# Performance work log

Measured on AMD Instinct MI355X. Metric: run time of the kernel, lower is better.

The kernel has to match this reference:

```python
import math
import jax
import jax.numpy as jnp
from jax import lax

D_MODEL = 2048
BATCH = 2
SEQ = 4096
DEPTH = 4
DEC_BATCH = 32
DEC_SEQ = 8
PAST_LEN = 16384

MIX_W = D_MODEL // 2
N_BRANCH = 3
GLA_HEADS = 4
GLA_DK = MIX_W // 2 // GLA_HEADS
GLA_DV = MIX_W // GLA_HEADS
GLA_RANK = 16
GLA_TAU = 16.0
GLA_CHUNK = 64
SWA_HEADS = 16
SWA_KV = 2
SWA_HD = MIX_W // SWA_HEADS
SWA_GROUP = SWA_HEADS // SWA_KV
WINDOW = 128
SWA_BLOCK = 128
N_BUCKETS = 32
MAX_DIST = 128
CONV_W = 3
N_MEM = 256
X_HEADS = 4
X_HD = 128
D_FF = ((8 * D_MODEL // 3 + 127) // 128) * 128
EPS = 1e-6
SPLIT_SIZES = (GLA_HEADS * GLA_DK, GLA_HEADS * GLA_DK, MIX_W, MIX_W, GLA_RANK,
               SWA_HEADS * SWA_HD, SWA_KV * SWA_HD, SWA_KV * SWA_HD,
               MIX_W, MIX_W, MIX_W, N_BRANCH * D_MODEL)
N_IN = sum(SPLIT_SIZES)


def rmsnorm(x, g):
    xf = x.astype(jnp.float32)
    y = xf * lax.rsqrt(jnp.mean(xf * xf, axis=-1, keepdims=True) + EPS)
    return (y * g.astype(jnp.float32)).astype(x.dtype)


def split_columns(z):
    idx, acc = [], 0
    for s in SPLIT_SIZES[:-1]:
        acc += s
        idx.append(acc)
    return jnp.split(z, idx, axis=-1)


def causal_dwconv(u, prev, w):
    T = u.shape[1]
    up = jnp.concatenate([prev.astype(u.dtype), u], axis=1)
    out = up[:, 0:T] * w[0]
    for j in range(1, CONV_W):
        out = out + up[:, j:j + T] * w[j]
    return out, up[:, T:]


def t5_bucket(dist):
    n = jnp.maximum(dist, 0)
    max_exact = N_BUCKETS // 2
    nf = jnp.maximum(n, 1).astype(jnp.float32)
    large = max_exact + (jnp.log(nf / max_exact) / math.log(MAX_DIST / max_exact)
                         * (N_BUCKETS - max_exact)).astype(jnp.int32)
    large = jnp.minimum(large, N_BUCKETS - 1)
    return jnp.where(n < max_exact, n, large)


def gla_chunked(q, k, v, lg, s0):
    B, T, H, _ = q.shape
    L = min(GLA_CHUNK, T)
    nc = -(-T // L)
    pad = nc * L - T

    def chunks(a):
        a = a.astype(jnp.float32)
        if pad:
            a = jnp.pad(a, ((0, 0), (0, pad), (0, 0), (0, 0)))
        return a.reshape(B, nc, L, H, a.shape[-1]).transpose(1, 0, 3, 2, 4)

    causal = jnp.tril(jnp.ones((L, L), dtype=bool))[:, :, None]

    def step(S, inp):
        qc, kc, vc, gc = inp
        b = jnp.cumsum(gc, axis=2)
        o = jnp.einsum('bhtd,bhdv->bhtv', qc * jnp.exp(b), S)
        decay = jnp.exp(jnp.where(causal, b[:, :, :, None, :] - b[:, :, None, :, :], -jnp.inf))
        a = jnp.einsum('bhtd,bhsd,bhtsd->bhts', qc, kc, decay)
        o = o + jnp.einsum('bhts,bhsv->bhtv', a, vc)
        b_end = b[:, :, -1:, :]
        S = (jnp.exp(b_end[:, :, 0, :, None]) * S
             + jnp.einsum('bhsd,bhsv->bhdv', kc * jnp.exp(b_end - b), vc))
        return S, o

    S, o = lax.scan(step, s0.astype(jnp.float32), (chunks(q), chunks(k), chunks(v), chunks(lg)))
    o = o.transpose(1, 0, 3, 2, 4).reshape(B, nc * L, H, -1)[:, :T]
    return o.astype(v.dtype), S.astype(s0.dtype)


def sink_attention(q, k, v, dist, valid, sinks, rel_bias):
    s = jnp.einsum('bnqkgd,bnskd->bnkgqs', q, k).astype(jnp.float32) * (SWA_HD ** -0.5)
    bias = rel_bias[t5_bucket(dist)].astype(jnp.float32)
    bias = bias.reshape(dist.shape + (SWA_KV, SWA_GROUP)).transpose(2, 3, 0, 1)
    s = jnp.where(valid[None, :, None, None], s + bias, -jnp.inf)
    sink = sinks.astype(jnp.float32).reshape(SWA_KV, SWA_GROUP)[:, :, None, None]
    m = jnp.maximum(jnp.max(s, axis=-1, keepdims=True), sink)
    p = jnp.exp(s - m)
    p = p / (jnp.sum(p, axis=-1, keepdims=True) + jnp.exp(sink - m))
    return jnp.einsum('bnkgqs,bnskd->bnqkgd', p.astype(v.dtype), v)


def swa_prompt(q, k, v, sinks, rel_bias):
    B, T = q.shape[:2]
    nb = T // SWA_BLOCK
    qb = q.reshape(B, nb, SWA_BLOCK, SWA_KV, SWA_GROUP, SWA_HD)

    def band(a):
        prev = jnp.concatenate([jnp.zeros_like(a[:, :SWA_BLOCK]), a[:, :T - SWA_BLOCK]], axis=1)
        return jnp.concatenate([prev.reshape(B, nb, SWA_BLOCK, SWA_KV, SWA_HD),
                                a.reshape(B, nb, SWA_BLOCK, SWA_KV, SWA_HD)], axis=2)

    i = jnp.arange(SWA_BLOCK)[:, None]
    j = jnp.arange(2 * SWA_BLOCK)[None, :]
    dist = SWA_BLOCK + i - j
    kpos = (jnp.arange(nb)[:, None, None] - 1) * SWA_BLOCK + j[None]
    valid = ((dist >= 0) & (dist <= WINDOW))[None] & (kpos >= 0)
    o = sink_attention(qb, band(k), band(v), dist, valid, sinks, rel_bias)
    return o.reshape(B, T, MIX_W), k[:, T - WINDOW:], v[:, T - WINDOW:]


def swa_sample(q, k, v, k_buf, v_buf, sinks, rel_bias):
    B, T = q.shape[:2]
    W = k_buf.shape[1]
    kc = jnp.concatenate([k_buf.astype(k.dtype), k], axis=1)
    vc = jnp.concatenate([v_buf.astype(v.dtype), v], axis=1)
    dist = W + jnp.arange(T)[:, None] - jnp.arange(W + T)[None, :]
    valid = ((dist >= 0) & (dist <= WINDOW))[None]
    o = sink_attention(q.reshape(B, 1, T, SWA_KV, SWA_GROUP, SWA_HD), kc[:, None], vc[:, None],
                       dist, valid, sinks, rel_bias)
    return o.reshape(B, T, MIX_W), kc[:, T:], vc[:, T:]


def parallel_mixers(h, w, rel_bias, gla_s0, swa_buf, conv_prev):
    B, T, _ = h.shape
    gq, gk, gv, gr, glr, sq, sk, sv, cb, cc, ch, gates = split_columns(h @ w['w_in'])
    lg = jax.nn.log_sigmoid((glr @ w['gla_gate_up'] + w['gla_gate_b']).astype(jnp.float32)) / GLA_TAU
    o, gla_S = gla_chunked(gq.reshape(B, T, GLA_HEADS, GLA_DK) * (GLA_DK ** -0.5),
                           gk.reshape(B, T, GLA_HEADS, GLA_DK),
                           gv.reshape(B, T, GLA_HEADS, GLA_DV),
                           lg.reshape(B, T, GLA_HEADS, GLA_DK), gla_s0)
    br_a = rmsnorm(o, w['gla_norm']).reshape(B, T, MIX_W) * jax.nn.silu(gr)
    sq = sq.reshape(B, T, SWA_KV, SWA_GROUP, SWA_HD)
    sk = sk.reshape(B, T, SWA_KV, SWA_HD)
    sv = sv.reshape(B, T, SWA_KV, SWA_HD)
    if swa_buf is None:
        br_b, kb, vb = swa_prompt(sq, sk, sv, w['swa_sinks'], rel_bias)
    else:
        br_b, kb, vb = swa_sample(sq, sk, sv, swa_buf[0], swa_buf[1], w['swa_sinks'], rel_bias)
    u, conv_buf = causal_dwconv(cc * ch, conv_prev, w['conv_w'])
    br_c = cb * u
    g = jax.nn.sigmoid(gates).reshape(B, T, N_BRANCH, D_MODEL)
    wb = w['w_branch']
    merged = (g[:, :, 0] * (br_a @ wb[0]) + g[:, :, 1] * (br_b @ wb[1]) + g[:, :, 2] * (br_c @ wb[2]))
    return merged @ w['w_out'], (gla_S, kb, vb, conv_buf)


def cross_attention(h, mem_k, mem_v, wq, wo):
    B, T, _ = h.shape
    q = (h @ wq).reshape(B, T, X_HEADS, X_HD)
    s = jnp.einsum('bthd,bmhd->bhtm', q, mem_k.astype(q.dtype)).astype(jnp.float32) * (X_HD ** -0.5)
    p = jax.nn.softmax(s, axis=-1).astype(h.dtype)
    o = jnp.einsum('bhtm,bmhd->bthd', p, mem_v.astype(h.dtype)).reshape(B, T, X_HEADS * X_HD)
    return o @ wo


def conv_ffn(h, w_up, cw, cbias, w_down, prev):
    u, g = jnp.split(h @ w_up, 2, axis=-1)
    gc, buf = causal_dwconv(g, prev, cw)
    return (jax.nn.silu(gc + cbias) * u) @ w_down, buf


def trunk_layer(x, w, rel_bias, gla_s0, swa_buf, conv_prev, ffn_prev, mem_k, mem_v):
    mix, (gla_S, kb, vb, conv_buf) = parallel_mixers(rmsnorm(x, w['norm_mix']), w, rel_bias,
                                                      gla_s0, swa_buf, conv_prev)
    x = x + mix
    x = x + cross_attention(rmsnorm(x, w['norm_x']), mem_k, mem_v, w['wx_q'], w['wx_o'])
    f, ffn_buf = conv_ffn(rmsnorm(x, w['norm_ffn']), w['ffn_up'], w['ffn_conv_w'], w['ffn_conv_b'],
                          w['ffn_down'], ffn_prev)
    return x + f, (gla_S, kb, vb, conv_buf, ffn_buf)


def setup_inputs(seed: int = 0) -> dict:
    key = jax.random.key(seed)
    ks = jax.random.split(key, 40)
    f32 = jnp.float32

    def nrm(k, shape, scale):
        return jax.random.normal(k, shape, f32) * scale

    def gain(k, shape):
        return 1.0 + 0.01 * jax.random.normal(k, shape, f32)

    W = min(WINDOW, PAST_LEN)
    return {
        'x_prompt': nrm(ks[0], (BATCH, SEQ, D_MODEL), 1.0),
        'x_sample': nrm(ks[1], (DEC_BATCH, DEC_SEQ, D_MODEL), 1.0),
        'state_gla': nrm(ks[2], (DEPTH, DEC_BATCH, GLA_HEADS, GLA_DK, GLA_DV), 1.0),
        'cache_swa_k': nrm(ks[3], (DEPTH, DEC_BATCH, W, SWA_KV, SWA_HD), 1.0),
        'cache_swa_v': nrm(ks[4], (DEPTH, DEC_BATCH, W, SWA_KV, SWA_HD), 1.0),
        'state_conv': nrm(ks[5], (DEPTH, DEC_BATCH, CONV_W - 1, MIX_W), 1.0),
        'state_ffn': nrm(ks[6], (DEPTH, DEC_BATCH, CONV_W - 1, D_FF), 1.0),
        'cache_mem_k': nrm(ks[7], (DEPTH, DEC_BATCH, N_MEM, X_HEADS, X_HD), 1.0),
        'cache_mem_v': nrm(ks[8], (DEPTH, DEC_BATCH, N_MEM, X_HEADS, X_HD), 1.0),
        'mem_prompt': nrm(ks[9], (BATCH, N_MEM, D_MODEL), 1.0),
        'norm_mix': gain(ks[10], (DEPTH, D_MODEL)),
        'w_in': nrm(ks[11], (DEPTH, D_MODEL, N_IN), D_MODEL ** -0.5),
        'gla_gate_up': nrm(ks[12], (DEPTH, GLA_RANK, GLA_HEADS * GLA_DK), GLA_RANK ** -0.5),
        'gla_gate_b': nrm(ks[13], (DEPTH, GLA_HEADS * GLA_DK), 0.1),
        'gla_norm': gain(ks[14], (DEPTH, GLA_DV)),
        'swa_sinks': nrm(ks[15], (DEPTH, SWA_HEADS), 0.5),
        'rel_bias': nrm(ks[16], (N_BUCKETS, SWA_HEADS), 0.5),
        'conv_w': nrm(ks[17], (DEPTH, CONV_W, MIX_W), CONV_W ** -0.5),
        'w_branch': nrm(ks[18], (DEPTH, N_BRANCH, MIX_W, D_MODEL), MIX_W ** -0.5),
        'w_out': nrm(ks[19], (DEPTH, D_MODEL, D_MODEL), D_MODEL ** -0.5),
        'norm_x': gain(ks[20], (DEPTH, D_MODEL)),
        'wx_q': nrm(ks[21], (DEPTH, D_MODEL, X_HEADS * X_HD), D_MODEL ** -0.5),
        'wx_k': nrm(ks[22], (DEPTH, D_MODEL, X_HEADS * X_HD), D_MODEL ** -0.5),
        'wx_v': nrm(ks[23], (DEPTH, D_MODEL, X_HEADS * X_HD), D_MODEL ** -0.5),
        'wx_o': nrm(ks[24], (DEPTH, X_HEADS * X_HD, D_MODEL), (X_HEADS * X_HD) ** -0.5),
        'norm_ffn': gain(ks[25], (DEPTH, D_MODEL)),
        'ffn_up': nrm(ks[26], (DEPTH, D_MODEL, 2 * D_FF), D_MODEL ** -0.5),
        'ffn_conv_w': nrm(ks[27], (DEPTH, CONV_W, D_FF), CONV_W ** -0.5),
        'ffn_conv_b': nrm(ks[28], (DEPTH, D_FF), 0.01),
        'ffn_down': nrm(ks[29], (DEPTH, D_FF, D_MODEL), D_FF ** -0.5),
        'norm_final': gain(ks[30], (D_MODEL,)),
    }

# ... rest of the reference not shown
```

## Files before the change

### kernel.hip

```cpp
#include <hip/hip_runtime.h>
#include <cstdio>
#include <cstdint>
#include <cmath>
#define MK_PER_PHASE 0
namespace pg8 {
#define PG8_LAS __attribute__((address_space(3)))
typedef unsigned short bf16_t;
typedef short bf16x8 __attribute__((ext_vector_type(8)));
typedef float f32x4 __attribute__((ext_vector_type(4)));
typedef unsigned u32x4 __attribute__((ext_vector_type(4)));
constexpr int BM = 256, BK = 64, HALF = 128, HTB = HALF * BK * 2  , STAGE_BYTES = 8 * HTB, NXCD = 8, WGM = 8;

__host__ __device__ __forceinline__ int lds_byte(int r, int c) { const int st = (r >> 4) * 2 + (c >> 5), rr = r & 15, cc = c & 31, ob = rr * 64 + cc * 2; return st * 1024 + (ob ^ (((ob >> 9) & 1) << 5)); }
__host__ __device__ __forceinline__ void stage_rc(int b, int& R, int& C) { const int st = b / 1024, sb = b % 1024, swz = sb ^ (((sb >> 9) & 1) << 5); R = (st >> 1) * 16 + swz / 64; C = (st & 1) * 32 + (swz % 64) / 2; }
__host__ __device__ __forceinline__ int perm32(int rho) { const int n = rho >> 4, i = rho & 15; return 8 * (i >> 2) + 4 * n + (i & 3); }

struct Unit { int pm, pn; };
struct Gemm { const bf16_t* A; const bf16_t* Bt; int M, N, K; };

struct StaticOrder {
    int nM, nN, nwg, G, c;
    __host__ __device__ void init(int M, int N, int G_, int c_) { nM = M / BM; nN = N / BM; nwg = nM * nN; G = G_; c = c_; }
    __host__ __device__ bool next(int i, Unit& u) const {
        const long L = (long)i * G + c; if (L >= nwg) return false;
// ... 232 lines not shown
                for (int m = 0; m < 4; ++m)
#pragma unroll
                    for (int n = 0; n < 2; ++n) acc[a][b][m][n] = (f32x4){0.f, 0.f, 0.f, 0.f};
        cur = nxt; cA = nA; cB = nB; ++ui;
        if constexpr (ALIGN_EPI) { if (wr == 1) PG8_BAR; }
    }
    PG8_WAIT_V(0);
    if constexpr (!ALIGN_EPI) { if (wr == 0) PG8_BAR; }
    PG8_BAR;
    if constexpr (Epi::AFTER_DRAIN) { E.fused(acc, cur, wr, wc, fr, fq, lds, wid, lane); S.done(cur); }
#undef PG8_SA
#undef PG8_SB
#undef PG8_STAGE
#undef PG8_LDA
#undef PG8_LDB
#undef PG8_MMA
#undef PG8_WAIT_V
#undef PG8_WAIT_L
#undef PG8_BAR
#undef PG8_SCHED
}
}

constexpr int NWAVES = 8, NTHR = 512;
constexpr int DM = 2048, SEQ = 4096, NBP = 2, DEPTH = 4, NBS = 32, TS = 8;
constexpr int MP = NBP * SEQ, MS = NBS * TS, M = MP + MS;
constexpr int MIXW = 1024, GH = 4, GDK = 128, GDV = 256, GRANK = 16;
constexpr int SH = 16, SKV = 2, SHD = 64, WIN = 128;
constexpr int NMEM = 256, XH = 4, XHD = 128, XW = XH * XHD;
constexpr int DFF = 5504, NIN = 13584, NINP = 13824;
constexpr float EPS = 1e-6f;
constexpr int ZC_GQ = 0, ZC_GK = 512, ZC_GV = 1024, ZC_GR = 2048, ZC_SQ = 3072, ZC_SK = 4096, ZC_SV = 4224, ZC_CB = 4352, ZC_CC = 5376, ZC_CH = 6400, ZC_GATE = 7424, ZC_GLR = 13568;
static_assert(ZC_GATE % 256 == 0 && ZC_GLR % 256 == 0 && ZC_GLR + 16 == NIN && NINP % 256 == 0, "z layout");
constexpr size_t O_YP = 0, O_YS = O_YP + (size_t)MP * DM, O_GLAP = O_YS + (size_t)MS * DM, O_GLAS = O_GLAP + (size_t)DEPTH * NBP * GH * GDK * GDV,
                 O_SKP = O_GLAS + (size_t)DEPTH * NBS * GH * GDK * GDV, O_SVP = O_SKP + (size_t)DEPTH * NBP * WIN * SKV * SHD, O_SKS = O_SVP + (size_t)DEPTH * NBP * WIN * SKV * SHD,
                 O_SVS = O_SKS + (size_t)DEPTH * NBS * WIN * SKV * SHD, O_CONVP = O_SVS + (size_t)DEPTH * NBS * WIN * SKV * SHD, O_CONVS = O_CONVP + (size_t)DEPTH * NBP * 2 * MIXW,
                 O_FFNP = O_CONVS + (size_t)DEPTH * NBS * 2 * MIXW, O_FFNS = O_FFNP + (size_t)DEPTH * NBP * 2 * DFF, O_MKP = O_FFNS + (size_t)DEPTH * NBS * 2 * DFF,
                 O_MVP = O_MKP + (size_t)DEPTH * NBP * NMEM * XW, O_END = O_MVP + (size_t)DEPTH * NBP * NMEM * XW;
static_assert(O_END == 43456512, "output size");
enum { I_XP = 0, I_XS, I_SGLA, I_CSK, I_CSV, I_SCONV, I_SFFN, I_CMK, I_CMV, I_MEMP, I_NMIX, I_WIN, I_GUP, I_GB, I_GNORM, I_SINK, I_RELB, I_CONVW, I_WBR, I_WOUT, I_NX, I_WXQ, I_WXK, I_WXV, I_WXO,
       I_NFFN, I_FUP, I_FCW, I_FCB, I_FDN, I_NFIN, N_INPUTS };
static_assert(N_INPUTS == 31, "inputs");

constexpr size_t MiB = 1u << 20;
constexpr size_t al1m(size_t x) { return (x + MiB - 1) / MiB * MiB; }
constexpr size_t WS_CTL = 0, CTL_ZERO_BYTES = 1 * MiB;
constexpr size_t SZ_WIN = (size_t)NINP * DM * 2, SZ_WBR = (size_t)3 * DM * MIXW * 2, SZ_WOUT = (size_t)DM * DM * 2, SZ_WXQ = (size_t)XW * DM * 2, SZ_WXKV = (size_t)2 * XW * DM * 2,
                 SZ_WXO = (size_t)DM * XW * 2, SZ_WUP = (size_t)2 * DFF * DM * 2, SZ_WDN = (size_t)DM * DFF * 2;
constexpr size_t WS_WIN = 2 * MiB, WS_WBR = al1m(WS_WIN + DEPTH * SZ_WIN), WS_WOUT = al1m(WS_WBR + DEPTH * SZ_WBR), WS_WXQ = al1m(WS_WOUT + DEPTH * SZ_WOUT),
                 WS_WXKV = al1m(WS_WXQ + DEPTH * SZ_WXQ), WS_WXO = al1m(WS_WXKV + DEPTH * SZ_WXKV), WS_WUP = al1m(WS_WXO + DEPTH * SZ_WXO), WS_WDN = al1m(WS_WUP + DEPTH * SZ_WUP);
constexpr size_t WS_X = al1m(WS_WDN + DEPTH * SZ_WDN), WS_XB = al1m(WS_X + (size_t)M * DM * 4), WS_SSQ = al1m(WS_XB + (size_t)M * DM * 2), WS_Z = al1m(WS_SSQ + (size_t)M * 32 * 4),
                 WS_BR = al1m(WS_Z + (size_t)M * NINP * 2), WS_MG = al1m(WS_BR + (size_t)3 * M * MIXW * 2), WS_XQ = al1m(WS_MG + (size_t)M * DM * 2), WS_XO = al1m(WS_XQ + (size_t)M * XW * 2),
                 WS_UG = al1m(WS_XO + (size_t)M * XW * 2), WS_ACT = al1m(WS_UG + (size_t)M * 2 * DFF * 2), WS_MEMB = al1m(WS_ACT + (size_t)M * DFF * 2), WS_MEMKV = al1m(WS_MEMB + (size_t)NBP * NMEM * DM * 2),
                 WS_GLAU = al1m(WS_MEMKV + (size_t)DEPTH * NBP * NMEM * 2 * XW * 2), WS_GLAD = al1m(WS_GLAU + (size_t)512 * GDK * GDV * 4), WS_END = al1m(WS_GLAD + (size_t)512 * GDK * 4);
constexpr size_t PROBE_OFF = WS_END - WS_X, WS_END2 = WS_END + (WS_Z - WS_X);
constexpr int CW_TMO = 0, CW_CODE = 1, CW_BAR = 4096;

constexpr int RING_OFF = 0, RING_BYTES = 131072;
constexpr int LDSCTL_OFF = 146944, MISC_OFF = LDSCTL_OFF + 320;
constexpr int LDS_BYTES = 147456;
static_assert(MISC_OFF + 128 <= LDS_BYTES && LDSCTL_OFF >= RING_BYTES, "LDS map");

#define GAS __attribute__((address_space(1)))
#define LAS __attribute__((address_space(3)))
typedef unsigned short bf16;
typedef unsigned v4u __attribute__((ext_vector_type(4)));
typedef unsigned v2u __attribute__((ext_vector_type(2)));
typedef float f32x4 __attribute__((ext_vector_type(4)));
typedef float f32x2 __attribute__((ext_vector_type(2)));
typedef GAS unsigned gu32;
#define RLX_AGENT __ATOMIC_RELAXED, __HIP_MEMORY_SCOPE_AGENT
#define LDS_WAIT() asm volatile("s_waitcnt lgkmcnt(0)" ::: "memory")
#define VM_WAIT() asm volatile("s_waitcnt vmcnt(0)" ::: "memory")
__device__ __forceinline__ float bflo(unsigned w) { return __uint_as_float(w << 16); }
__device__ __forceinline__ float bfhi(unsigned w) { return __uint_as_float(w & 0xffff0000u); }
__device__ __forceinline__ float bf1(bf16 h) { return __uint_as_float(((unsigned)h) << 16); }
__device__ __forceinline__ unsigned pk2(float lo, float hi) { return pg8::cvt_pk_bf16(lo, hi); }
__device__ __forceinline__ void unpack8(const v4u w, float (&f)[8]) { f[0] = bflo(w.x); f[1] = bfhi(w.x); f[2] = bflo(w.y); f[3] = bfhi(w.y); f[4] = bflo(w.z); f[5] = bfhi(w.z); f[6] = bflo(w.w); f[7] = bfhi(w.w); }
__device__ __forceinline__ v4u pack8(const float (&f)[8]) { v4u w; w.x = pk2(f[0], f[1]); w.y = pk2(f[2], f[3]); w.z = pk2(f[4], f[5]); w.w = pk2(f[6], f[7]); return w; }
__device__ __forceinline__ float sigm(float v) { return 1.0f / (1.0f + __expf(-v)); }
__device__ __forceinline__ float wave_sum(float v) {
#pragma unroll
    for (int o = 1; o < 64; o <<= 1) v += __shfl_xor(v, o);
    return v;
}
#define XB_TMO      128
#define XB_XCNT(j)  (256  + 64 * (j))
#define XB_XSUB(j)  (1280 + 64 * (j))
#define XB_XGEN(j)  (2304 + 64 * (j))
#define XB_TOP      3328
#define XB_TOPGEN   3392
#define XCD_BAR_WORDS 3456
#define XB_SPIN_CAP (1u << 18)

__device__ __forceinline__ unsigned xb_ld(unsigned* p)              { return __hip_atomic_load(p, __ATOMIC_RELAXED, __HIP_MEMORY_SCOPE_AGENT); }
__device__ __forceinline__ unsigned xb_add(unsigned* p, unsigned v) { return __hip_atomic_fetch_add(p, v, __ATOMIC_RELAXED, __HIP_MEMORY_SCOPE_AGENT); }
__device__ __forceinline__ unsigned xb_xcc_id() { return (unsigned)__builtin_amdgcn_s_getreg((3 << 11) | 20) & 0xFu; }
#define XB_SPIN(cond, bar) do { unsigned _sp = 0; while (cond) { __builtin_amdgcn_s_sleep(1); \
    if ((++_sp & 255u) == 0u) { if (xb_ld(&(bar)[XB_TMO])) break; if (_sp > XB_SPIN_CAP) { atomicAdd(&(bar)[XB_TMO], 1u); break; } } } } while (0)

struct XcdBarrier {
    unsigned* bar; unsigned x; unsigned wv;
    volatile LAS unsigned* st;
};

__device__ __forceinline__ unsigned xb_lane() { return __builtin_amdgcn_mbcnt_hi(~0u, __builtin_amdgcn_mbcnt_lo(~0u, 0u)); }
__device__ __forceinline__ XcdBarrier xcd_barrier_post(unsigned* bar, volatile LAS unsigned* st, unsigned wv) {
// ... 256 lines not shown
}

__device__ __forceinline__ void conv_phase(const Args& A, Frame& F0, int l) {
    unsigned char* const ws_ = (unsigned char*)(GAS unsigned char*)karg64<KA_WS>();
    float* const out_ = (float*)(GAS float*)karg64<KA_OUT>();
    const float* const in_I_CONVW = (const float*)(const GAS float*)karg64<8 * I_CONVW>();
    const float* const in_I_SCONV = (const float*)(const GAS float*)karg64<8 * I_SCONV>();
    Frame F = F0; LAUNDER(F);
    const float* cw = in_I_CONVW + (size_t)l * 3 * MIXW; const bf16* Z = (const bf16*)(ws_ + WS_Z); bf16* BRC = (bf16*)(ws_ + WS_BR) + (size_t)2 * M * MIXW;
#pragma unroll 1
    for (int idx = F.vcu * NTHR + F.tid; idx < (M / 8) * (MIXW / 8); idx += F.G * NTHR) {
        const int row0 = (idx >> 7) * 8, c = (idx & 127) * 8; const bool smp = row0 >= MP; const int b = smp ? (row0 - MP) >> 3 : row0 >> 12, t0 = smp ? 0 : (row0 & (SEQ - 1));
        v4u cc[10], ch[10], cbv[8];
#pragma unroll
        for (int k = 0; k < 10; ++k) { cc[k] = (v4u){0u, 0u, 0u, 0u}; ch[k] = cc[k];
            if (k >= 2 || t0 > 0) { const bf16* zr = Z + (size_t)(row0 + k - 2) * NINP + c; cc[k] = *(const v4u*)(zr + ZC_CC); ch[k] = *(const v4u*)(zr + ZC_CH); } }
#pragma unroll
        for (int k = 0; k < 8; ++k) cbv[k] = *(const v4u*)(Z + (size_t)(row0 + k) * NINP + ZC_CB + c);
        float w0[8], w1[8], w2[8];
#pragma unroll
        for (int i = 0; i < 8; ++i) { w0[i] = cw[c + i]; w1[i] = cw[MIXW + c + i]; w2[i] = cw[2 * MIXW + c + i]; }
        float u2[8], u1[8], u0[8];
        { float a[8], d[8]; unpack8(cc[0], a); unpack8(ch[0], d);
#pragma unroll
          for (int i = 0; i < 8; ++i) u2[i] = a[i] * d[i];
          unpack8(cc[1], a); unpack8(ch[1], d);
#pragma unroll
          for (int i = 0; i < 8; ++i) u1[i] = a[i] * d[i]; }
        if (smp) { const float* sp = in_I_SCONV + (((size_t)l * NBS + b) * 2) * MIXW + c; const f32x4 a0 = *(const f32x4*)sp, a1 = *(const f32x4*)(sp + 4), b0 = *(const f32x4*)(sp + MIXW), b1 = *(const f32x4*)(sp + MIXW + 4);
#pragma unroll
            for (int i = 0; i < 4; ++i) { u2[i] = a0[i]; u2[4 + i] = a1[i]; u1[i] = b0[i]; u1[4 + i] = b1[i]; } }
#pragma unroll
        for (int k = 0; k < 8; ++k) { float a[8], d[8], cbf[8], o[8]; unpack8(cc[k + 2], a); unpack8(ch[k + 2], d); unpack8(cbv[k], cbf);
#pragma unroll
            for (int i = 0; i < 8; ++i) { u0[i] = a[i] * d[i]; o[i] = cbf[i] * (w0[i] * u2[i] + w1[i] * u1[i] + w2[i] * u0[i]); }
            *(v4u*)(BRC + (size_t)(row0 + k) * MIXW + c) = pack8(o);
            if (k >= 6 && (smp || t0 == SEQ - 8)) { float* dst = out_ + (smp ? O_CONVS + (((size_t)l * NBS + b) * 2 + (k - 6)) * MIXW : O_CONVP + (((size_t)l * NBP + b) * 2 + (k - 6)) * MIXW) + c;
                *(f32x4*)dst = (f32x4){u0[0], u0[1], u0[2], u0[3]}; *(f32x4*)(dst + 4) = (f32x4){u0[4], u0[5], u0[6], u0[7]}; }
#pragma unroll
            for (int i = 0; i < 8; ++i) { u2[i] = u1[i]; u1[i] = u0[i]; } }
    }
}

__device__ __forceinline__ void gla_stage_wg(const Args& A, Frame& F, int l, int h, LAS float* wgs) {
    const float* const in_I_GB = (const float*)(const GAS float*)karg64<8 * I_GB>();
    const float* const in_I_GUP = (const float*)(const GAS float*)karg64<8 * I_GUP>();
    for (int i = F.tid; i < 16 * 128; i += NTHR) wgs[i] = in_I_GUP[(size_t)l * GRANK * 512 + (i >> 7) * 512 + h * 128 + (i & 127)];
    if (F.tid < 128) wgs[2048 + F.tid] = in_I_GB[l * 512 + h * 128 + F.tid];
}
__device__ __forceinline__ float gla_lg(const float (&gl)[16], LAS const float* wgs, int d) {
    float zg = wgs[2048 + d];
#pragma unroll
    for (int r = 0; r < 16; ++r) zg += gl[r] * wgs[r * 128 + d];
    return (fminf(zg, 0.f) - log1pf(__expf(-fabsf(zg)))) * (1.0f / 16.0f);
}
__device__ __forceinline__ void load_glr(const bf16* zr, float (&gl)[16]) {
    float a[8], b[8]; unpack8(*(const v4u*)zr, a); unpack8(*(const v4u*)(zr + 8), b);
#pragma unroll
    for (int i = 0; i < 8; ++i) { gl[i] = a[i]; gl[8 + i] = b[i]; }
}
__device__ __forceinline__ void gla_chunk_b(const Args& A, Frame& F, int l, int row0, int h, LAS float* bl, LAS float* wgs) {
    unsigned char* const ws_ = (unsigned char*)(GAS unsigned char*)karg64<KA_WS>();
    gla_stage_wg(A, F, l, h, wgs);
    __syncthreads();
    { const int t = F.tid >> 3, dg = F.tid & 7; float gl[16]; load_glr(((bf16*)(ws_ + WS_Z)) + (size_t)(row0 + t) * NINP + ZC_GLR, gl);
#pragma unroll 4
      for (int dd = 0; dd < 16; ++dd) { const int d = dg * 16 + dd; bl[t * 128 + d] = gla_lg(gl, wgs, d); } }
    __syncthreads();
    if (F.tid < 128) { float a = 0.f; for (int t = 0; t < 64; ++t) { a += bl[t * 128 + F.tid]; bl[t * 128 + F.tid] = a; } }
    __syncthreads();
}

typedef short bf16x8 __attribute__((ext_vector_type(8)));
typedef short v4i16_t __attribute__((ext_vector_type(4)));
#define MFMA16(a, b, c) __builtin_amdgcn_mfma_f32_16x16x32_bf16((a), (b), (c), 0, 0, 0)
__device__ __forceinline__ bf16x8 frag_row(LAS const unsigned char* T, int stride, int r0, int k0, int lane) {
    return *(LAS const bf16x8*)(T + (r0 + (lane & 15)) * stride + (k0 + 8 * (lane >> 4)) * 2);
}
__device__ __forceinline__ bf16x8 frag_tr(LAS const unsigned char* T, int stride, int rlo, int rhi, int n0, int lane) {
    const int q = (lane & 15) >> 2, p = lane & 3;
    const v4i16_t lo = __builtin_amdgcn_ds_read_tr16_b64_v4i16((LAS v4i16_t*)(T + (rlo + q) * stride + n0 * 2 + 8 * p));
    const v4i16_t hi = __builtin_amdgcn_ds_read_tr16_b64_v4i16((LAS v4i16_t*)(T + (rhi + q) * stride + n0 * 2 + 8 * p));
    return (bf16x8){lo[0], lo[1], lo[2], lo[3], hi[0], hi[1], hi[2], hi[3]};
}
__device__ __forceinline__ bf16x8 pack_p(const f32x4 a, const f32x4 b) {
    v4u w; w.x = pk2(a[0], a[1]); w.y = pk2(a[2], a[3]); w.z = pk2(b[0], b[1]); w.w = pk2(b[2], b[3]); return __builtin_bit_cast(bf16x8, w);
}

constexpr int SW_STR = 160, SW_ROWS = 208, SW_K = 0, SW_V = SW_ROWS * SW_STR, SW_BT = 2 * SW_ROWS * SW_STR;
__device__ __forceinline__ void swa_tile(LAS const unsigned char* Ks, LAS const unsigned char* Vs, LAS const float* bt, float sink, const bf16* qrow, bf16* orow, int krow0, int kmin, bool store, int lane) {
    const int n = lane & 15, g = lane >> 4;
    bf16x8 qf[2];
#pragma unroll
    for (int ks = 0; ks < 2; ++ks) qf[ks] = *(const bf16x8*)(qrow + 32 * ks + 8 * g);
    f32x4 s[10];
#pragma unroll
    for (int mt = 0; mt < 10; ++mt) { s[mt] = (f32x4){0.f, 0.f, 0.f, 0.f};
#pragma unroll
        for (int ks = 0; ks < 2; ++ks) s[mt] = MFMA16(frag_row(Ks, SW_STR, krow0 + 16 * mt, 32 * ks, lane), qf[ks], s[mt]); }
    float mx = sink;
#pragma unroll
    for (int mt = 0; mt < 10; ++mt)
#pragma unroll
        for (int i = 0; i < 4; ++i) { const int kcol = 16 * mt + 4 * g + i, dist = n + 128 - kcol; const bool valid = (dist >= 0) && (dist <= 128) && (kcol >= kmin);
            const int di = dist < 0 ? 0 : (dist > 128 ? 128 : dist); const float v = valid ? s[mt][i] + bt[di] : -INFINITY; s[mt][i] = v; mx = fmaxf(mx, v); }
    mx = fmaxf(mx, __shfl_xor(mx, 16)); mx = fmaxf(mx, __shfl_xor(mx, 32));
    float sum = 0.f;
// ... 116 lines not shown
            const int b = u >> 6, h = (u >> 4) & 3, q0 = (u & 15) * 256;
            for (int i = F.tid; i < 256 * 16; i += NTHR) { const int mrow = i >> 4, c8 = i & 15; const bf16* src = (const bf16*)(ws_ + WS_MEMKV) + ((size_t)l * 512 + b * 256 + mrow) * 1024 + h * 128 + c8 * 8;
                *(LAS v4u*)(Ks + mrow * XA_STR + c8 * 16) = *(const v4u*)src; *(LAS v4u*)(Vs + mrow * XA_STR + c8 * 16) = *(const v4u*)(src + 512); }
            __syncthreads();
#pragma unroll 1
            for (int qt = F.wave; qt < 16; qt += NWAVES) { int ln = F.lane; asm volatile("" : "+v"(ln)); const size_t row = (size_t)b * SEQ + q0 + 16 * qt + (ln & 15);
                xattn_tile(Ks, Vs, XQ + row * XW + h * 128, XO + row * XW + h * 128, true, ln); }
        } else {
            const int su = u - 128, b = su >> 2, h = su & 3;
            for (int i = F.tid; i < 256 * 16; i += NTHR) { const int mrow = i >> 4, c8 = i & 15; const size_t o = (((size_t)l * NBS + b) * NMEM + mrow) * XW + h * 128 + c8 * 8; float fk[8], fv[8];
                const f32x4 a0 = *(const f32x4*)(in_I_CMK + o), a1 = *(const f32x4*)(in_I_CMK + o + 4), b0 = *(const f32x4*)(in_I_CMV + o), b1 = *(const f32x4*)(in_I_CMV + o + 4);
#pragma unroll
                for (int k = 0; k < 4; ++k) { fk[k] = a0[k]; fk[4 + k] = a1[k]; fv[k] = b0[k]; fv[4 + k] = b1[k]; }
                *(LAS v4u*)(Ks + mrow * XA_STR + c8 * 16) = pack8(fk); *(LAS v4u*)(Vs + mrow * XA_STR + c8 * 16) = pack8(fv); }
            __syncthreads();
            if (F.wave == 0) { const int n = F.lane & 15; const size_t row = (size_t)MP + b * TS + (n & 7);
                xattn_tile(Ks, Vs, XQ + row * XW + h * 128, XO + row * XW + h * 128, n < 8, F.lane); }
        }
    }
    __syncthreads();
}

__device__ __forceinline__ void gla_scan16(const bf16* Z, int row0, int lane, int wave, LAS const float* wgs, float (&bb)[16], float (&bend)[16]) {
    float gl[16]; load_glr(Z + (size_t)(row0 + lane) * NINP + ZC_GLR, gl);
#pragma unroll
    for (int dd = 0; dd < 16; ++dd) { float x = gla_lg(gl, wgs, 16 * wave + dd);
#pragma unroll
        for (int off = 1; off < 64; off <<= 1) { const float y = __shfl_up(x, off); if (lane >= off) x += y; }
        bb[dd] = x; bend[dd] = __shfl(x, 63); }
}
__device__ __forceinline__ void load16(const bf16* p, float (&f)[16]) {
    float a[8], b[8]; unpack8(*(const v4u*)p, a); unpack8(*(const v4u*)(p + 8), b);
#pragma unroll
    for (int i = 0; i < 8; ++i) { f[i] = a[i]; f[8 + i] = b[i]; }
}
__device__ __forceinline__ void store16_lds(LAS unsigned char* p, const float (&f)[16]) {
    v4u w0, w1; w0.x = pk2(f[0], f[1]); w0.y = pk2(f[2], f[3]); w0.z = pk2(f[4], f[5]); w0.w = pk2(f[6], f[7]); w1.x = pk2(f[8], f[9]); w1.y = pk2(f[10], f[11]); w1.z = pk2(f[12], f[13]); w1.w = pk2(f[14], f[15]);
    *(LAS v4u*)p = w0; *(LAS v4u*)(p + 16) = w1;
}
constexpr int G1_KSTR = 288, G1_VSTR = 544, G1_WGS = 0, G1_KT = 9216, G1_V = G1_KT + 64 * G1_KSTR;
__device__ __forceinline__ void gla_pass1_prompt_mfma(const Args& A, Frame& F, int l, int u) {
    unsigned char* const ws_ = (unsigned char*)(GAS unsigned char*)karg64<KA_WS>();
    LAS float* wgs = (LAS float*)(F.lds + G1_WGS); LAS unsigned char* Kt = F.lds + G1_KT; LAS unsigned char* Vb = F.lds + G1_V;
    const bf16* Z = (const bf16*)(ws_ + WS_Z);
    const int bh = u >> 6, c = u & 63, b = bh >> 2, h = bh & 3, row0 = b * SEQ + c * 64, lane = F.lane, w = F.wave;
    gla_stage_wg(A, F, l, h, wgs);
#pragma unroll 2
    for (int i = F.tid; i < 64 * 32; i += NTHR) { const int t = i >> 5, c8 = i & 31; *(LAS v4u*)(Vb + t * G1_VSTR + c8 * 16) = *(const v4u*)(Z + (size_t)(row0 + t) * NINP + ZC_GV + h * 256 + c8 * 8); }
    __syncthreads();
    { float bb[16], bend[16], k[16]; gla_scan16(Z, row0, lane, w, wgs, bb, bend); load16(Z + (size_t)(row0 + lane) * NINP + ZC_GK + h * 128 + 16 * w, k);
#pragma unroll
      for (int dd = 0; dd < 16; ++dd) k[dd] *= __expf(bend[dd] - bb[dd]);
      store16_lds(Kt + lane * G1_KSTR + 32 * w, k);
      if (lane == 0) {
#pragma unroll
          for (int dd = 0; dd < 16; ++dd) ((float*)(ws_ + WS_GLAD))[(size_t)u * 128 + 16 * w + dd] = __expf(bend[dd]); } }
    __syncthreads();
    const int g = lane >> 4, n = lane & 15;
    bf16x8 af[2];
#pragma unroll
    for (int ks = 0; ks < 2; ++ks) af[ks] = frag_tr(Kt, G1_KSTR, 32 * ks + 8 * g, 32 * ks + 8 * g + 4, 16 * w, lane);
    float* U = (float*)(ws_ + WS_GLAU) + (size_t)u * GDK * GDV;
#pragma unroll 4
    for (int nt = 0; nt < 16; ++nt) { f32x4 acc = (f32x4){0.f, 0.f, 0.f, 0.f};
#pragma unroll
        for (int ks = 0; ks < 2; ++ks) acc = MFMA16(af[ks], frag_tr(Vb, G1_VSTR, 32 * ks + 8 * g, 32 * ks + 8 * g + 4, 16 * nt, lane), acc);
#pragma unroll
        for (int i = 0; i < 4; ++i) U[(size_t)(16 * w + 4 * g + i) * 256 + 16 * nt + n] = acc[i]; }
}
constexpr int G3_QSTR = 272, G3_VSTR = 528, G3_PSTR = 160, G3_QD = 0, G3_KD = 64 * G3_QSTR, G3_V = 2 * 64 * G3_QSTR, G3_S = G3_V + 64 * G3_VSTR, G3_PM = G3_S + 128 * G3_VSTR, G3_END = G3_PM + 64 * G3_PSTR;
static_assert(G3_END <= 146944 && 64 * 260 * 4 <= 128 * G3_VSTR && 8704 <= 64 * G3_PSTR, "pass-3 LDS map");
__device__ __forceinline__ void gla_pass3_mfma(const Args& A, Frame& F0, int l) {
    unsigned char* const ws_ = (unsigned char*)(GAS unsigned char*)karg64<KA_WS>();
    const float* const in_I_GNORM = (const float*)(const GAS float*)karg64<8 * I_GNORM>();
    Frame F = F0; LAUNDER(F);
    LAS unsigned char* Qd = F.lds + G3_QD; LAS unsigned char* Kd = F.lds + G3_KD; LAS unsigned char* Vb = F.lds + G3_V; LAS unsigned char* Sb = F.lds + G3_S; LAS unsigned char* Pm = F.lds + G3_PM;
    LAS float* wgs = (LAS float*)Pm; LAS float* Of = (LAS float*)Sb;
    const bf16* Z = (const bf16*)(ws_ + WS_Z); bf16* BRA = (bf16*)(ws_ + WS_BR);
#pragma unroll 1
    for (int u = F.vcu; u < 512; u += F.G) {
        asm volatile("" : "+v"(F.tid), "+v"(F.lane));
        const int lane = F.lane, w = F.wave, g = lane >> 4, n = lane & 15;
        __syncthreads();
        const int bh = u >> 6, c = u & 63, b = bh >> 2, h = bh & 3, row0 = b * SEQ + c * 64;
        gla_stage_wg(A, F, l, h, wgs);
#pragma unroll 2
        for (int i = F.tid; i < 64 * 32; i += NTHR) { const int t = i >> 5, c8 = i & 31; *(LAS v4u*)(Vb + t * G3_VSTR + c8 * 16) = *(const v4u*)(Z + (size_t)(row0 + t) * NINP + ZC_GV + h * 256 + c8 * 8); }
        { const float* S = (const float*)(ws_ + WS_GLAU) + (size_t)u * GDK * GDV;
#pragma unroll 2
          for (int i = F.tid; i < 128 * 32; i += NTHR) { const int d = i >> 5, c8 = i & 31; const f32x4 s0 = *(const f32x4*)(S + d * 256 + c8 * 8), s1 = *(const f32x4*)(S + d * 256 + c8 * 8 + 4);
              v4u wv; wv.x = pk2(s0[0], s0[1]); wv.y = pk2(s0[2], s0[3]); wv.z = pk2(s1[0], s1[1]); wv.w = pk2(s1[2], s1[3]); *(LAS v4u*)(Sb + d * G3_VSTR + c8 * 16) = wv; } }
        __syncthreads();
        { float bb[16], bend[16], q[16], k[16]; gla_scan16(Z, row0, lane, w, wgs, bb, bend);
          load16(Z + (size_t)(row0 + lane) * NINP + ZC_GQ + h * 128 + 16 * w, q); load16(Z + (size_t)(row0 + lane) * NINP + ZC_GK + h * 128 + 16 * w, k);
#pragma unroll
          for (int dd = 0; dd < 16; ++dd) { q[dd] *= __expf(bb[dd]); k[dd] *= __expf(-bb[dd]); }
          store16_lds(Qd + lane * G3_QSTR + 32 * w, q); store16_lds(Kd + lane * G3_QSTR + 32 * w, k); }
        __syncthreads();
        {
            const int mt = w >> 1;
#pragma unroll
            for (int j = 0; j < 2; ++j) { const int nt = 2 * (w & 1) + j; f32x4 acc = (f32x4){0.f, 0.f, 0.f, 0.f};
#pragma unroll
                for (int ks = 0; ks < 4; ++ks) acc = MFMA16(frag_row(Qd, G3_QSTR, 16 * mt, 32 * ks, lane), frag_row(Kd, G3_QSTR, 16 * nt, 32 * ks, lane), acc);
#pragma unroll
                for (int i = 0; i < 4; ++i) { const int t = 16 * mt + 4 * g + i, s = 16 * nt + n; *(LAS bf16*)(Pm + t * G3_PSTR + s * 2) = (bf16)(pk2((s <= t) ? acc[i] : 0.f, 0.f) & 0xffffu); } }
        }
        __syncthreads();
        f32x4 o[4][2];
#pragma unroll
        for (int mt = 0; mt < 4; ++mt) { o[mt][0] = (f32x4){0.f, 0.f, 0.f, 0.f}; o[mt][1] = (f32x4){0.f, 0.f, 0.f, 0.f}; }
#pragma unroll
        for (int j = 0; j < 2; ++j) { const int nt = 2 * w + j;
#pragma unroll
            for (int ks = 0; ks < 4; ++ks) { const bf16x8 bf = frag_tr(Sb, G3_VSTR, 32 * ks + 8 * g, 32 * ks + 8 * g + 4, 16 * nt, lane);
#pragma unroll
                for (int mt = 0; mt < 4; ++mt) o[mt][j] = MFMA16(frag_row(Qd, G3_QSTR, 16 * mt, 32 * ks, lane), bf, o[mt][j]); }
#pragma unroll
            for (int ks = 0; ks < 2; ++ks) { const bf16x8 bf = frag_tr(Vb, G3_VSTR, 32 * ks + 8 * g, 32 * ks + 8 * g + 4, 16 * nt, lane);
#pragma unroll
                for (int mt = 0; mt < 4; ++mt) o[mt][j] = MFMA16(frag_row(Pm, G3_PSTR, 16 * mt, 32 * ks, lane), bf, o[mt][j]); } }
        __syncthreads();
#pragma unroll
        for (int mt = 0; mt < 4; ++mt)
#pragma unroll
            for (int j = 0; j < 2; ++j)
#pragma unroll
                for (int i = 0; i < 4; ++i) Of[(16 * mt + 4 * g + i) * 260 + 16 * (2 * w + j) + n] = o[mt][j][i];
        __syncthreads();
        {
            const int tb = F.tid >> 5, vb = F.tid & 31; float gn[8];
#pragma unroll
            for (int j = 0; j < 8; ++j) gn[j] = in_I_GNORM[l * GDV + 8 * vb + j];
#pragma unroll
            for (int i = 0; i < 4; ++i) { const int t = 4 * tb + i; const f32x4 o0 = *(LAS const f32x4*)(Of + t * 260 + 8 * vb), o1 = *(LAS const f32x4*)(Of + t * 260 + 8 * vb + 4);
                float ov[8] = {o0[0], o0[1], o0[2], o0[3], o1[0], o1[1], o1[2], o1[3]}; float ss = 0.f;
#pragma unroll
                for (int j = 0; j < 8; ++j) ss += ov[j] * ov[j];
#pragma unroll
                for (int x = 1; x < 32; x <<= 1) ss += __shfl_xor(ss, x);
                const float rs = rsqrtf(ss * (1.0f / 256.0f) + EPS); const int row = row0 + t; float gv[8], r[8]; unpack8(*(const v4u*)(Z + (size_t)row * NINP + ZC_GR + h * 256 + 8 * vb), gv);
#pragma unroll
                for (int j = 0; j < 8; ++j) r[j] = ov[j] * rs * gn[j] * gv[j] * sigm(gv[j]);
                *(v4u*)(BRA + (size_t)row * MIXW + h * 256 + 8 * vb) = pack8(r); }
        }
    }
    __syncthreads();
}
__device__ __forceinline__ void gla_pass1(const Args& A, Frame& F0, int l) {
    unsigned char* const ws_ = (unsigned char*)(GAS unsigned char*)karg64<KA_WS>();
    float* const out_ = (float*)(GAS float*)karg64<KA_OUT>();
    const float* const in_I_GNORM = (const float*)(const GAS float*)karg64<8 * I_GNORM>();
    const float* const in_I_SGLA = (const float*)(const GAS float*)karg64<8 * I_SGLA>();
    Frame F = F0; LAUNDER(F);
    LAS float* bl = (LAS float*)(F.lds); LAS float* kt = (LAS float*)(F.lds + 32768); LAS float* wgs = (LAS float*)(F.lds + 65536);
#pragma unroll 1
    for (int u = F.vcu; u < 512 + 128; u += F.G) {
        asm volatile("" : "+v"(F.tid), "+v"(F.lane));
        __syncthreads();
        if (u < 512) {
            gla_pass1_prompt_mfma(A, F, l, u);
        } else {
            const int su = u - 512, b = su >> 2, h = su & 3, row0 = MP + b * TS;
            LAS float* qs = (LAS float*)(F.lds); LAS float* ks = qs + 1024; LAS float* es = qs + 2048; LAS float* vs = qs + 3072; LAS float* red = qs + 5120;
            gla_stage_wg(A, F, l, h, wgs);
            __syncthreads();
            { const int t = F.tid >> 6, dp = F.tid & 63; float gl[16]; load_glr(((bf16*)(ws_ + WS_Z)) + (size_t)(row0 + t) * NINP + ZC_GLR, gl);
              es[t * 128 + 2 * dp] = __expf(gla_lg(gl, wgs, 2 * dp)); es[t * 128 + 2 * dp + 1] = __expf(gla_lg(gl, wgs, 2 * dp + 1)); }
            for (int i = F.tid; i < 8 * 128; i += NTHR) { const int t = i >> 7, d = i & 127; const bf16* zr = ((bf16*)(ws_ + WS_Z)) + (size_t)(row0 + t) * NINP + h * 128 + d; qs[i] = bf1(zr[ZC_GQ]); ks[i] = bf1(zr[ZC_GK]); }
            for (int i = F.tid; i < 8 * 256; i += NTHR) { const int t = i >> 8, v = i & 255; vs[i] = bf1(((bf16*)(ws_ + WS_Z))[(size_t)(row0 + t) * NINP + ZC_GV + h * 256 + v]); }
            __syncthreads();
            const int v = F.tid & 255, half = F.tid >> 8; const size_t sidx = (((size_t)l * NBS + b) * GH + h) * GDK * GDV;
            const float* S0 = in_I_SGLA + sidx + (size_t)(64 * half) * 256 + v;
            float S[64];
#pragma unroll
            for (int i = 0; i < 64; ++i) S[i] = S0[i * 256];
            for (int t = 0; t < 8; ++t) { const float vv = vs[t * 256 + v]; float part = 0.f;
#pragma unroll
                for (int i = 0; i < 64; ++i) { const int d = 64 * half + i; S[i] = es[t * 128 + d] * S[i] + ks[t * 128 + d] * vv; part += qs[t * 128 + d] * S[i]; }
                red[(t * 2 + half) * 256 + v] = part; }
            float* So = out_ + O_GLAS + sidx + (size_t)(64 * half) * 256 + v;
#pragma unroll
            for (int i = 0; i < 64; ++i) So[i * 256] = S[i];
            __syncthreads();
            { const int t = F.wave, row = row0 + t; float o[4]; float ss = 0.f;
#pragma unroll
              for (int k = 0; k < 4; ++k) { const int vv = F.lane + 64 * k; o[k] = red[(t * 2) * 256 + vv] + red[(t * 2 + 1) * 256 + vv]; ss += o[k] * o[k]; }
              ss = wave_sum(ss); const float rs = rsqrtf(ss * (1.0f / 256.0f) + EPS);
#pragma unroll
              for (int k = 0; k < 4; ++k) { const int vv = F.lane + 64 * k; const float g = bf1(((bf16*)(ws_ + WS_Z))[(size_t)row * NINP + ZC_GR + h * 256 + vv]);
                  ((bf16*)(ws_ + WS_BR))[(size_t)row * MIXW + h * 256 + vv] = (bf16)(pk2(o[k] * rs * in_I_GNORM[l * GDV + vv] * g * sigm(g), 0.f) & 0xffffu); } }
        }
    }
    __syncthreads();
}
__device__ __forceinline__ void gla_pass2(const Args& A, Frame& F0, int l) {
    unsigned char* const ws_ = (unsigned char*)(GAS unsigned char*)karg64<KA_WS>();
    float* const out_ = (float*)(GAS float*)karg64<KA_OUT>();
    Frame F = F0; LAUNDER(F);
    for (int e = F.vcu * NTHR + F.tid; e < 8 * GDK * GDV; e += F.G * NTHR) {
        const int bh = e >> 15, dv = e & 32767, d = dv >> 8;
        float* U = ((float*)(ws_ + WS_GLAU)) + (size_t)bh * 64 * GDK * GDV + dv; const float* D = ((float*)(ws_ + WS_GLAD)) + (size_t)bh * 64 * 128 + d;
        float S = 0.f;
        for (int c0 = 0; c0 < 64; c0 += 8) { float uu[8], dd[8];
#pragma unroll
            for (int k = 0; k < 8; ++k) { uu[k] = U[(size_t)(c0 + k) * GDK * GDV]; dd[k] = D[(c0 + k) * 128]; }
#pragma unroll
            for (int k = 0; k < 8; ++k) { U[(size_t)(c0 + k) * GDK * GDV] = S; S = dd[k] * S + uu[k]; } }
        out_[O_GLAP + ((size_t)l * 8 + bh) * GDK * GDV + dv] = S;
    }
}
__device__ __forceinline__ void gla_pass3(const Args& A, Frame& F0, int l) {
    unsigned char* const ws_ = (unsigned char*)(GAS unsigned char*)karg64<KA_WS>();
    const float* const in_I_GNORM = (const float*)(const GAS float*)karg64<8 * I_GNORM>();
    Frame F = F0; LAUNDER(F);
    LAS float* bl = (LAS float*)(F.lds); LAS float* qdT = (LAS float*)(F.lds + 32768); LAS float* kdT = (LAS float*)(F.lds + 67584); LAS float* Am = (LAS float*)(F.lds + 102400); LAS float* wgs = (LAS float*)(F.lds + 119808);
    for (int u = F.vcu; u < 512; u += F.G) {
        __syncthreads();
        const int bh = u >> 6, c = u & 63, b = bh >> 2, h = bh & 3, row0 = b * SEQ + c * 64;
        gla_chunk_b(A, F, l, row0, h, bl, wgs);
        { const int t = F.tid & 63, dg = F.tid >> 6; const bf16* zr = ((bf16*)(ws_ + WS_Z)) + (size_t)(row0 + t) * NINP + h * 128 + dg * 16; float q[16], k[16];
          { float a[8], bb[8]; unpack8(*(const v4u*)(zr + ZC_GQ), a); unpack8(*(const v4u*)(zr + ZC_GQ + 8), bb);
#pragma unroll
            for (int i = 0; i < 8; ++i) { q[i] = a[i]; q[8 + i] = bb[i]; }
            unpack8(*(const v4u*)(zr + ZC_GK), a); unpack8(*(const v4u*)(zr + ZC_GK + 8), bb);
#pragma unroll
            for (int i = 0; i < 8; ++i) { k[i] = a[i]; k[8 + i] = bb[i]; } }
#pragma unroll
          for (int i = 0; i < 16; ++i) { const int d = dg * 16 + i; const float bb = bl[t * 128 + d]; qdT[d * 68 + t] = q[i] * __expf(bb); kdT[d * 68 + t] = k[i] * __expf(-bb); } }
        __syncthreads();
        const int tb = F.tid >> 5, vb = F.tid & 31;
        {
            float a[4][2];
#pragma unroll
            for (int i = 0; i < 4; ++i) { a[i][0] = 0.f; a[i][1] = 0.f; }
            for (int d = 0; d < 128; ++d) { const f32x4 qq = *(LAS const f32x4*)(qdT + d * 68 + 4 * tb); const f32x2 kk = *(LAS const f32x2*)(kdT + d * 68 + 2 * vb);
#pragma unroll
                for (int i = 0; i < 4; ++i) { a[i][0] += qq[i] * kk[0]; a[i][1] += qq[i] * kk[1]; } }
#pragma unroll
            for (int i = 0; i < 4; ++i)
#pragma unroll
                for (int j = 0; j < 2; ++j) { const int t = 4 * tb + i, s = 2 * vb + j; Am[s * 68 + t] = (s <= t) ? a[i][j] : 0.f; }
        }
        float o[4][8];
#pragma unroll
        for (int i = 0; i < 4; ++i)
#pragma unroll
            for (int j = 0; j < 8; ++j) o[i][j] = 0.f;
        { const float* S = ((float*)(ws_ + WS_GLAU)) + (size_t)u * GDK * GDV + 8 * vb;
          for (int d = 0; d < 128; ++d) { const f32x4 qq = *(LAS const f32x4*)(qdT + d * 68 + 4 * tb); const f32x4 s0 = *(const f32x4*)(S + d * 256), s1 = *(const f32x4*)(S + d * 256 + 4);
#pragma unroll
              for (int i = 0; i < 4; ++i)
#pragma unroll
                  for (int j = 0; j < 4; ++j) { o[i][j] += qq[i] * s0[j]; o[i][4 + j] += qq[i] * s1[j]; } } }
        __syncthreads();
        for (int s = 0; s < 64; ++s) { const f32x4 aa = *(LAS const f32x4*)(Am + s * 68 + 4 * tb); float vv[8]; unpack8(*(const v4u*)(((bf16*)(ws_ + WS_Z)) + (size_t)(row0 + s) * NINP + ZC_GV + h * 256 + 8 * vb), vv);
#pragma unroll
            for (int i = 0; i < 4; ++i)
#pragma unroll
                for (int j = 0; j < 8; ++j) o[i][j] += aa[i] * vv[j]; }
        float gn[8];
#pragma unroll
// ... 333 lines not shown
```

Baseline: 6.744 ms.

## Store GLA inter-chunk states as transposed bf16 and cache forget-gate cumsums

The chunked GLA pass-1 now writes its per-chunk state update transposed (v-major) and saves the per-token cumulative log-forget values to a new workspace buffer. The inter-chunk scan in pass 2 emits the prefix states directly as bf16 in that transposed layout, using a wider unroll. Pass 3 then skips re-running the gate scan and re-staging the fp32 state into LDS, and reads MFMA B-fragments straight from global bf16. The log1p in the gate is swapped for a fast log. In exchange there is extra workspace traffic for the cached cumsums, and fragments now come from global memory rather than LDS.

Result: no change. 6.650 ms (-1.4%).

```diff
diff --git a/kernel.hip b/kernel.hip
--- a/kernel.hip
+++ b/kernel.hip
@@ -308,7 +308,7 @@
 constexpr size_t WS_X = al1m(WS_WDN + DEPTH * SZ_WDN), WS_XB = al1m(WS_X + (size_t)M * DM * 4), WS_SSQ = al1m(WS_XB + (size_t)M * DM * 2), WS_Z = al1m(WS_SSQ + (size_t)M * 32 * 4),
                  WS_BR = al1m(WS_Z + (size_t)M * NINP * 2), WS_MG = al1m(WS_BR + (size_t)3 * M * MIXW * 2), WS_XQ = al1m(WS_MG + (size_t)M * DM * 2), WS_XO = al1m(WS_XQ + (size_t)M * XW * 2),
                  WS_UG = al1m(WS_XO + (size_t)M * XW * 2), WS_ACT = al1m(WS_UG + (size_t)M * 2 * DFF * 2), WS_MEMB = al1m(WS_ACT + (size_t)M * DFF * 2), WS_MEMKV = al1m(WS_MEMB + (size_t)NBP * NMEM * DM * 2),
-                 WS_GLAU = al1m(WS_MEMKV + (size_t)DEPTH * NBP * NMEM * 2 * XW * 2), WS_GLAD = al1m(WS_GLAU + (size_t)512 * GDK * GDV * 4), WS_END = al1m(WS_GLAD + (size_t)512 * GDK * 4);
+                 WS_GLAU = al1m(WS_MEMKV + (size_t)DEPTH * NBP * NMEM * 2 * XW * 2), WS_GLAD = al1m(WS_GLAU + (size_t)512 * GDK * GDV * 4), WS_GLAS = al1m(WS_GLAD + (size_t)512 * GDK * 4), WS_GLAB = al1m(WS_GLAS + (size_t)512 * GDK * GDV * 2), WS_END = al1m(WS_GLAB + (size_t)512 * 64 * GDK * 4);
 constexpr size_t PROBE_OFF = WS_END - WS_X, WS_END2 = WS_END + (WS_Z - WS_X);
 constexpr int CW_TMO = 0, CW_CODE = 1, CW_BAR = 4096;
 
@@ -671,7 +671,7 @@
     float zg = wgs[2048 + d];
 #pragma unroll
     for (int r = 0; r < 16; ++r) zg += gl[r] * wgs[r * 128 + d];
-    return (fminf(zg, 0.f) - log1pf(__expf(-fabsf(zg)))) * (1.0f / 16.0f);
+    return (fminf(zg, 0.f) - __logf(1.0f + __expf(-fabsf(zg)))) * (1.0f / 16.0f);
 }
 __device__ __forceinline__ void load_glr(const bf16* zr, float (&gl)[16]) {
     float a[8], b[8]; unpack8(*(const v4u*)zr, a); unpack8(*(const v4u*)(zr + 8), b);
@@ -894,6 +894,9 @@
 #pragma unroll
       for (int dd = 0; dd < 16; ++dd) k[dd] *= __expf(bend[dd] - bb[dd]);
       store16_lds(Kt + lane * G1_KSTR + 32 * w, k);
+      { float* bo = (float*)(ws_ + WS_GLAB) + ((size_t)u * 64 + lane) * 128 + 16 * w;
+#pragma unroll
+        for (int q4 = 0; q4 < 4; ++q4) *(f32x4*)(bo + 4 * q4) = (f32x4){bb[4 * q4], bb[4 * q4 + 1], bb[4 * q4 + 2], bb[4 * q4 + 3]}; }
       if (lane == 0) {
 #pragma unroll
           for (int dd = 0; dd < 16; ++dd) ((float*)(ws_ + WS_GLAD))[(size_t)u * 128 + 16 * w + dd] = __expf(bend[dd]); } }
@@ -907,8 +910,7 @@
     for (int nt = 0; nt < 16; ++nt) { f32x4 acc = (f32x4){0.f, 0.f, 0.f, 0.f};
 #pragma unroll
         for (int ks = 0; ks < 2; ++ks) acc = MFMA16(af[ks], frag_tr(Vb, G1_VSTR, 32 * ks + 8 * g, 32 * ks + 8 * g + 4, 16 * nt, lane), acc);
-#pragma unroll
-        for (int i = 0; i < 4; ++i) U[(size_t)(16 * w + 4 * g + i) * 256 + 16 * nt + n] = acc[i]; }
+        *(f32x4*)(U + (size_t)(16 * nt + n) * 128 + 16 * w + 4 * g) = acc; }
 }
 constexpr int G3_QSTR = 272, G3_VSTR = 528, G3_PSTR = 160, G3_QD = 0, G3_KD = 64 * G3_QSTR, G3_V = 2 * 64 * G3_QSTR, G3_S = G3_V + 64 * G3_VSTR, G3_PM = G3_S + 128 * G3_VSTR, G3_END = G3_PM + 64 * G3_PSTR;
 static_assert(G3_END <= 146944 && 64 * 260 * 4 <= 128 * G3_VSTR && 8704 <= 64 * G3_PSTR, "pass-3 LDS map");
@@ -924,16 +926,13 @@
         asm volatile("" : "+v"(F.tid), "+v"(F.lane));
         const int lane = F.lane, w = F.wave, g = lane >> 4, n = lane & 15;
         __syncthreads();
-        const int bh = u >> 6, c = u & 63, b = bh >> 2, h = bh & 3, row0 = b * SEQ + c * 64;
-        gla_stage_wg(A, F, l, h, wgs);
+        const int bh = u >> 6, c = u & 63, b = bh >> 2, h = bh & 3, row0 = b * SEQ + c * 64; const bf16* Sg = (const bf16*)(ws_ + WS_GLAS) + (size_t)u * GDK * GDV;
 #pragma unroll 2
         for (int i = F.tid; i < 64 * 32; i += NTHR) { const int t = i >> 5, c8 = i & 31; *(LAS v4u*)(Vb + t * G3_VSTR + c8 * 16) = *(const v4u*)(Z + (size_t)(row0 + t) * NINP + ZC_GV + h * 256 + c8 * 8); }
-        { const float* S = (const float*)(ws_ + WS_GLAU) + (size_t)u * GDK * GDV;
-#pragma unroll 2
-          for (int i = F.tid; i < 128 * 32; i += NTHR) { const int d = i >> 5, c8 = i & 31; const f32x4 s0 = *(const f32x4*)(S + d * 256 + c8 * 8), s1 = *(const f32x4*)(S + d * 256 + c8 * 8 + 4);
-              v4u wv; wv.x = pk2(s0[0], s0[1]); wv.y = pk2(s0[2], s0[3]); wv.z = pk2(s1[0], s1[1]); wv.w = pk2(s1[2], s1[3]); *(LAS v4u*)(Sb + d * G3_VSTR + c8 * 16) = wv; } }
-        __syncthreads();
-        { float bb[16], bend[16], q[16], k[16]; gla_scan16(Z, row0, lane, w, wgs, bb, bend);
+        { float bb[16], q[16], k[16];
+          { const float* bi = (const float*)(ws_ + WS_GLAB) + ((size_t)u * 64 + lane) * 128 + 16 * w;
+#pragma unroll
+            for (int q4 = 0; q4 < 4; ++q4) { const f32x4 t4 = *(const f32x4*)(bi + 4 * q4); bb[4 * q4] = t4[0]; bb[4 * q4 + 1] = t4[1]; bb[4 * q4 + 2] = t4[2]; bb[4 * q4 + 3] = t4[3]; } }
           load16(Z + (size_t)(row0 + lane) * NINP + ZC_GQ + h * 128 + 16 * w, q); load16(Z + (size_t)(row0 + lane) * NINP + ZC_GK + h * 128 + 16 * w, k);
 #pragma unroll
           for (int dd = 0; dd < 16; ++dd) { q[dd] *= __expf(bb[dd]); k[dd] *= __expf(-bb[dd]); }
@@ -955,7 +954,7 @@
 #pragma unroll
         for (int j = 0; j < 2; ++j) { const int nt = 2 * w + j;
 #pragma unroll
-            for (int ks = 0; ks < 4; ++ks) { const bf16x8 bf = frag_tr(Sb, G3_VSTR, 32 * ks + 8 * g, 32 * ks + 8 * g + 4, 16 * nt, lane);
+            for (int ks = 0; ks < 4; ++ks) { const bf16x8 bf = *(const bf16x8*)(Sg + (size_t)(16 * nt + n) * 128 + 32 * ks + 8 * g);
 #pragma unroll
                 for (int mt = 0; mt < 4; ++mt) o[mt][j] = MFMA16(frag_row(Qd, G3_QSTR, 16 * mt, 32 * ks, lane), bf, o[mt][j]); }
 #pragma unroll
@@ -1040,16 +1039,19 @@
     unsigned char* const ws_ = (unsigned char*)(GAS unsigned char*)karg64<KA_WS>();
     float* const out_ = (float*)(GAS float*)karg64<KA_OUT>();
     Frame F = F0; LAUNDER(F);
+#pragma unroll 1
     for (int e = F.vcu * NTHR + F.tid; e < 8 * GDK * GDV; e += F.G * NTHR) {
-        const int bh = e >> 15, dv = e & 32767, d = dv >> 8;
-        float* U = ((float*)(ws_ + WS_GLAU)) + (size_t)bh * 64 * GDK * GDV + dv; const float* D = ((float*)(ws_ + WS_GLAD)) + (size_t)bh * 64 * 128 + d;
+        const int bh = e >> 15, vd = e & 32767, v = vd >> 7, d = vd & 127;
+        const float* U = ((const float*)(ws_ + WS_GLAU)) + (size_t)bh * 64 * GDK * GDV + vd; const float* D = ((const float*)(ws_ + WS_GLAD)) + (size_t)bh * 64 * 128 + d;
+        bf16* Sg = ((bf16*)(ws_ + WS_GLAS)) + (size_t)bh * 64 * GDK * GDV + vd;
         float S = 0.f;
-        for (int c0 = 0; c0 < 64; c0 += 8) { float uu[8], dd[8];
-#pragma unroll
-            for (int k = 0; k < 8; ++k) { uu[k] = U[(size_t)(c0 + k) * GDK * GDV]; dd[k] = D[(c0 + k) * 128]; }
-#pragma unroll
-            for (int k = 0; k < 8; ++k) { U[(size_t)(c0 + k) * GDK * GDV] = S; S = dd[k] * S + uu[k]; } }
-        out_[O_GLAP + ((size_t)l * 8 + bh) * GDK * GDV + dv] = S;
+#pragma unroll 1
+        for (int c0 = 0; c0 < 64; c0 += 16) { float uu[16], dd[16];
+#pragma unroll
+            for (int k = 0; k < 16; ++k) { uu[k] = U[(size_t)(c0 + k) * GDK * GDV]; dd[k] = D[(c0 + k) * 128]; }
+#pragma unroll
+            for (int k = 0; k < 16; ++k) { Sg[(size_t)(c0 + k) * GDK * GDV] = (bf16)(pk2(S, 0.f) & 0xffffu); S = dd[k] * S + uu[k]; } }
+        out_[O_GLAP + ((size_t)l * 8 + bh) * GDK * GDV + (size_t)d * GDV + v] = S;
     }
 }
 __device__ __forceinline__ void gla_pass3(const Args& A, Frame& F0, int l) {
```
